# Kernel tuning notes

Measured on AMD Instinct MI355X. Metric: run time of the kernel, lower is better.

## Reference

```python
import math
import jax, jax.numpy as jnp
from jax import lax


D_MODEL = 1024
BATCH = 4
SEQ = 4096
DEPTH = 4
DEC_BATCH = 8
DEC_SEQ = 8192

N_MIXERS = 2
N_A_LAYERS = (DEPTH + 1) // 2
N_B_LAYERS = DEPTH // 2
CHUNK = 128
GMLP_WIDTH = D_MODEL
GMLP_GROUPS = 8
GMLP_GROUP_DIM = GMLP_WIDTH // GMLP_GROUPS
DIFF_HEADS = 8
DIFF_HEAD_DIM = D_MODEL // (2 * DIFF_HEADS)
DIFF_V_DIM = 2 * DIFF_HEAD_DIM
D_FF = 2816
CONV_WIDTH = 3
ROPE_THETA = 10000.0
NORM_EPS = 1e-6
SUBLN_EPS = 1e-5
BLOCK_Q = 128


def rmsnorm(x, g, eps=NORM_EPS):
    xf = x.astype(jnp.float32)
    y = xf * lax.rsqrt(jnp.mean(xf * xf, axis=-1, keepdims=True) + eps)
    return (y * g.astype(jnp.float32)).astype(x.dtype)


def rope(x):
    S, dh = x.shape[1], x.shape[-1]
    pos = jnp.arange(S, dtype=jnp.float32)
    inv_freq = ROPE_THETA ** (-jnp.arange(0, dh, 2, dtype=jnp.float32) / dh)
    ang = pos[:, None] * inv_freq[None, :]
    ang = jnp.concatenate([ang, ang], axis=-1)
    cos = jnp.cos(ang)[None, :, None, :].astype(x.dtype)
    sin = jnp.sin(ang)[None, :, None, :].astype(x.dtype)
    x1, x2 = jnp.split(x, 2, axis=-1)
    rot = jnp.concatenate([-x2, x1], axis=-1)
    return x * cos + rot * sin


def gmlp_mixer(h, w_in, v_gain, w_s, b_s, w_out):
    B, S, _ = h.shape
    z = jax.nn.gelu(h @ w_in)
    u, v = jnp.split(z, 2, axis=-1)
    v = rmsnorm(v, v_gain)
    v = v.reshape(B, S // CHUNK, CHUNK, GMLP_GROUPS, GMLP_GROUP_DIM)
    v = jnp.einsum('gpq,bcqgd->bcpgd', w_s, v) + b_s.T[None, None, :, :, None]
    y = u * v.reshape(B, S, GMLP_WIDTH)
    return y @ w_out


def diff_attention(h, w_qkv, lam_q1, lam_k1, lam_q2, lam_k2, subln_g, w_out, layer_idx):
    B, S, _ = h.shape
    H, dh = DIFF_HEADS, DIFF_HEAD_DIM
    q, k, v = jnp.split(h @ w_qkv, 3, axis=-1)
    q = rope(q.reshape(B, S, 2 * H, dh)).reshape(B, S, H, 2, dh)
    k = rope(k.reshape(B, S, 2 * H, dh)).reshape(B, S, H, 2, dh)
    v = v.reshape(B, S, H, DIFF_V_DIM)
    scale = dh ** -0.5
    lam_init = 0.8 - 0.6 * math.exp(-0.3 * layer_idx)
    f32 = jnp.float32
    lam = (jnp.exp(jnp.sum(lam_q1.astype(f32) * lam_k1.astype(f32)))
           - jnp.exp(jnp.sum(lam_q2.astype(f32) * lam_k2.astype(f32))) + lam_init)
    nb = S // BLOCK_Q
    qb = jnp.moveaxis(q.reshape(B, nb, BLOCK_Q, H, 2, dh), 1, 0)

    def block(qblk):
        s = jnp.einsum('bqhcd,bkhcd->bhcqk', qblk, k).astype(f32) * scale
        p = jax.nn.softmax(s, axis=-1)
        a = p[:, :, 0] - lam * p[:, :, 1]
        return jnp.einsum('bhqk,bkhe->bqhe', a.astype(v.dtype), v)

    o = lax.map(block, qb)
    o = jnp.moveaxis(o, 0, 1).reshape(B, S, H, DIFF_V_DIM)
    o = rmsnorm(o, subln_g, SUBLN_EPS) * (1.0 - lam_init)
    return o.reshape(B, S, H * DIFF_V_DIM) @ w_out


def conv_ffn(h, w_in, conv_w, conv_b, w_out):
    S = h.shape[1]
    a = h @ w_in
    half = CONV_WIDTH // 2
    ap = jnp.pad(a, ((0, 0), (half, half), (0, 0)))
    c = conv_b
    for t in range(CONV_WIDTH):
        c = c + ap[:, t:t + S] * conv_w[t]
    g, u = jnp.split(c, 2, axis=-1)
    return (jax.nn.silu(g) * u) @ w_out


def trunk(x, norm_mix, norm_ffn, norm_final,
          gmlp_w_in, gmlp_v_gain, gmlp_w_s, gmlp_b_s, gmlp_w_out,
          diff_w_qkv, diff_lam_q1, diff_lam_k1, diff_lam_q2, diff_lam_k2, diff_subln_g, diff_w_out,
          ffn_w_in, ffn_conv_w, ffn_conv_b, ffn_w_out):
    for i in range(DEPTH):
        h = rmsnorm(x, norm_mix[i])
        j = i // N_MIXERS
        if i % N_MIXERS == 0:
            x = x + gmlp_mixer(h, gmlp_w_in[j], gmlp_v_gain[j], gmlp_w_s[j], gmlp_b_s[j], gmlp_w_out[j])
        else:
            x = x + diff_attention(h, diff_w_qkv[j], diff_lam_q1[j], diff_lam_k1[j],
                                   diff_lam_q2[j], diff_lam_k2[j], diff_subln_g[j], diff_w_out[j], i)
        h = rmsnorm(x, norm_ffn[i])
        x = x + conv_ffn(h, ffn_w_in[i], ffn_conv_w[i], ffn_conv_b[i], ffn_w_out[i])
    return rmsnorm(x, norm_final)


def setup_inputs(seed: int = 0) -> dict:
    key = jax.random.key(seed)
    ks = jax.random.split(key, 24)
    f32 = jnp.float32
    nrm = lambda k, shape, s: (jax.random.normal(k, shape, f32) * s)
    res_scale = (2.0 * DEPTH) ** -0.5
    return {
        'x_prompt': nrm(ks[0], (BATCH, SEQ, D_MODEL), 1.0),
        'x_sample': nrm(ks[1], (DEC_BATCH, DEC_SEQ, D_MODEL), 1.0),
        'norm_mix': 1.0 + nrm(ks[2], (DEPTH, D_MODEL), 0.02),
        'norm_ffn': 1.0 + nrm(ks[3], (DEPTH, D_MODEL), 0.02),
        'norm_final': 1.0 + nrm(ks[4], (D_MODEL,), 0.02),
        'gmlp_w_in': nrm(ks[5], (N_A_LAYERS, D_MODEL, 2 * GMLP_WIDTH), D_MODEL ** -0.5),
        'gmlp_v_gain': 1.0 + nrm(ks[6], (N_A_LAYERS, GMLP_WIDTH), 0.02),
        'gmlp_w_s': nrm(ks[7], (N_A_LAYERS, GMLP_GROUPS, CHUNK, CHUNK), CHUNK ** -0.5),
        'gmlp_b_s': 1.0 + nrm(ks[8], (N_A_LAYERS, GMLP_GROUPS, CHUNK), 0.02),
        'gmlp_w_out': nrm(ks[9], (N_A_LAYERS, GMLP_WIDTH, D_MODEL), GMLP_WIDTH ** -0.5 * res_scale),
        'diff_w_qkv': nrm(ks[10], (N_B_LAYERS, D_MODEL, 3 * D_MODEL), D_MODEL ** -0.5),
        'diff_lam_q1': nrm(ks[11], (N_B_LAYERS, DIFF_HEAD_DIM), 0.1),
        'diff_lam_k1': nrm(ks[12], (N_B_LAYERS, DIFF_HEAD_DIM), 0.1),
        'diff_lam_q2': nrm(ks[13], (N_B_LAYERS, DIFF_HEAD_DIM), 0.1),
        'diff_lam_k2': nrm(ks[14], (N_B_LAYERS, DIFF_HEAD_DIM), 0.1),
        'diff_subln_g': 1.0 + nrm(ks[15], (N_B_LAYERS, DIFF_V_DIM), 0.02),
        'diff_w_out': nrm(ks[16], (N_B_LAYERS, D_MODEL, D_MODEL), D_MODEL ** -0.5 * res_scale),
        'ffn_w_in': nrm(ks[17], (DEPTH, D_MODEL, 2 * D_FF), D_MODEL ** -0.5),
        'ffn_conv_w': nrm(ks[18], (DEPTH, CONV_WIDTH, 2 * D_FF), CONV_WIDTH ** -0.5),
        'ffn_conv_b': nrm(ks[19], (DEPTH, 2 * D_FF), 0.01),
        'ffn_w_out': nrm(ks[20], (DEPTH, D_FF, D_MODEL), D_FF ** -0.5 * res_scale),
    }


def reference(x_prompt, x_sample, norm_mix, norm_ffn, norm_final,
              gmlp_w_in, gmlp_v_gain, gmlp_w_s, gmlp_b_s, gmlp_w_out,
              diff_w_qkv, diff_lam_q1, diff_lam_k1, diff_lam_q2, diff_lam_k2, diff_subln_g, diff_w_out,
              ffn_w_in, ffn_conv_w, ffn_conv_b, ffn_w_out):
    params = (norm_mix, norm_ffn, norm_final,
              gmlp_w_in, gmlp_v_gain, gmlp_w_s, gmlp_b_s, gmlp_w_out,
              diff_w_qkv, diff_lam_q1, diff_lam_k1, diff_lam_q2, diff_lam_k2, diff_subln_g, diff_w_out,
              ffn_w_in, ffn_conv_w, ffn_conv_b, ffn_w_out)
    y_prompt = trunk(x_prompt, *params)
    y_sample = trunk(x_sample, *params)
    return (y_prompt, y_sample)
```

## Files before the change

### kernel.hip

```cpp
#include <hip/hip_runtime.h>
#include <hip/hip_cooperative_groups.h>
#include <cmath>
#include <cstdio>
namespace cg = cooperative_groups;

typedef unsigned short bf16_t;
typedef short bf16x8 __attribute__((ext_vector_type(8)));
typedef float f32x16 __attribute__((ext_vector_type(16)));
typedef float f32x4 __attribute__((ext_vector_type(4)));
typedef float f32x2 __attribute__((ext_vector_type(2)));
typedef unsigned u32x4 __attribute__((ext_vector_type(4)));
typedef unsigned u32x2 __attribute__((ext_vector_type(2)));
typedef __bf16 bf16x2_t __attribute__((ext_vector_type(2)));

#define DI __device__ __forceinline__
#define MFMA(a, b, c) __builtin_amdgcn_mfma_f32_32x32x16_bf16((a), (b), (c), 0, 0, 0)
#define MFMA16(a, b, c) __builtin_amdgcn_mfma_f32_16x16x32_bf16((a), (b), (c), 0, 0, 0)
typedef f32x4 gacc_t[8][4];

constexpr int T = 81920, TP = 16384, D = 1024, NTH = 512;
constexpr int XB_LDS_OFF = 256 * 528 + 1024;
constexpr int LDS_BYTES = 256 * 528 + 1024 + 16;

constexpr size_t OFF_GIN = 0;
constexpr size_t OFF_GOUT = OFF_GIN + 2ull * 2048 * 1024 * 2;
constexpr size_t OFF_GS = OFF_GOUT + 2ull * 1024 * 1024 * 2;
constexpr size_t OFF_QKV = OFF_GS + 2ull * 8 * 128 * 128 * 2;
constexpr size_t OFF_DOUT = OFF_QKV + 2ull * 3072 * 1024 * 2;
constexpr size_t OFF_FIN = OFF_DOUT + 2ull * 1024 * 1024 * 2;
constexpr size_t OFF_FOUT = OFF_FIN + 4ull * 5632 * 1024 * 2;
constexpr size_t OFF_ROPE = OFF_FOUT + 4ull * 1024 * 2816 * 2;
constexpr size_t OFF_H = OFF_ROPE + 8192ull * 32 * 8;
constexpr size_t OFF_BIG = OFF_H + (size_t)T * 1024 * 2;
constexpr size_t OFF_HALO = OFF_BIG + (size_t)T * 3072 * 2;
constexpr size_t OFF_H2 = OFF_HALO + 320ull * 4 * 5632 * 2;
constexpr size_t OFF_SSQ = OFF_H2 + (size_t)T * 1024 * 2;
constexpr size_t OFF_BAR = OFF_SSQ + (size_t)T * 4 * 4;
constexpr size_t WS_END = OFF_BAR + 3456 * 4;
constexpr int RSTD_OFF = 256 * 528;

struct Params {
    const float* in[21];
    float* out;
    char* ws;
    float inv_freq[32];
};

DI unsigned pk2(float a, float b) { f32x2 v = {a, b}; bf16x2_t r = __builtin_convertvector(v, bf16x2_t); return __builtin_bit_cast(unsigned, r); }
DI bf16_t bf1(float a) { return (bf16_t)(pk2(a, 0.f) & 0xffffu); }
DI float bflo(unsigned w) { return __uint_as_float(w << 16); }
DI float bfhi(unsigned w) { return __uint_as_float(w & 0xffff0000u); }
DI float wave_sum(float v) {
#pragma unroll
    for (int o = 1; o < 64; o <<= 1) v += __shfl_xor(v, o);
    return v;
}
DI int crow(int i, int h) { return (i & 3) + 8 * (i >> 2) + 4 * h; }
DI int swz(int row, int chunk) { return row * 128 + ((chunk ^ ((row >> 1) & 7)) << 4); }
DI bf16x8 ldfrag(const char* lds, int row, int chunk) { return *(const bf16x8*)(lds + swz(row, chunk)); }
DI bool is_seq_start(int R) { return R < TP ? (R & 4095) == 0 : ((R - TP) & 8191) == 0; }

#define GAS __attribute__((address_space(1)))
#define LAS __attribute__((address_space(3)))
template <bool RSTD, bool SWAP>
DI void gemm_tile(gacc_t& acc, const bf16_t* __restrict__ A, int lda, const bf16_t* __restrict__ Bt, int ldb, int K,
                  char* lds, int tid, int wr, int wc, int lane, const float* ssq_row) {
#pragma unroll
    for (int m = 0; m < 8; ++m)
#pragma unroll
        for (int n = 0; n < 4; ++n)
#pragma unroll
            for (int j = 0; j < 4; ++j) acc[m][n][j] = 0.f;
    const int nk = K / 64;
    const int fr = lane & 15, fq = lane >> 4;
    const int srow = tid >> 3, sch = tid & 7;
    const int cl = sch ^ ((srow >> 1) & 7);
    const int wv = __builtin_amdgcn_readfirstlane(tid >> 6);
    const bf16_t* ap = A + (long)srow * lda + cl * 8;
    const bf16_t* bp = Bt + (long)srow * ldb + cl * 8;
    LAS char* l3 = (LAS char*)lds;
#define GEMM_ISSUE(KT, ST) do { \
        _Pragma("unroll") for (int i_ = 0; i_ < 4; ++i_) { \
            __builtin_amdgcn_global_load_lds((const GAS unsigned*)(ap + (long)(64 * i_) * lda + (KT) * 64), (LAS unsigned*)(l3 + (ST) * 65536 + i_ * 8192 + wv * 1024), 16, 0, 0); \
            __builtin_amdgcn_global_load_lds((const GAS unsigned*)(bp + (long)(64 * i_) * ldb + (KT) * 64), (LAS unsigned*)(l3 + (ST) * 65536 + 32768 + i_ * 8192 + wv * 1024), 16, 0, 0); \
        } } while (0)
    GEMM_ISSUE(0, 0);
    if (RSTD && tid < 256) {
        const f32x4 q = *(const f32x4*)ssq_row;
        ((float*)(lds + RSTD_OFF))[tid] = 1.0f / sqrtf(((q.x + q.y) + (q.z + q.w)) * (1.0f / 1024.0f) + 1e-6f);
    }
    asm volatile("s_waitcnt vmcnt(0)" ::: "memory");
    __syncthreads();
    for (int kt = 0; kt < nk; ++kt) {
        const char* cur = lds + (kt & 1) * 65536;
        if (kt + 1 < nk) GEMM_ISSUE(kt + 1, (kt + 1) & 1);
        bf16x8 bfr[2][4], afr[3];
#pragma unroll
        for (int n = 0; n < 4; ++n) bfr[0][n] = ldfrag(cur + 32768, wc * 64 + n * 16 + fr, fq);
        afr[0] = ldfrag(cur, wr * 128 + fr, fq);
        afr[1] = ldfrag(cur, wr * 128 + 16 + fr, fq);
#pragma unroll
        for (int idx = 0; idx < 16; ++idx) {
            const int ks = idx >> 3, m = idx & 7;
            if (idx < 14) afr[(idx + 2) % 3] = ldfrag(cur, wr * 128 + ((idx + 2) & 7) * 16 + fr, ((idx + 2) >> 3) * 4 + fq);
            if (ks == 0 && m >= 2 && m < 6) bfr[1][m - 2] = ldfrag(cur + 32768, wc * 64 + (m - 2) * 16 + fr, 4 + fq);
#pragma unroll
            for (int n = 0; n < 4; ++n) acc[m][n] = SWAP ? MFMA16(bfr[ks][n], afr[idx % 3], acc[m][n]) : MFMA16(afr[idx % 3], bfr[ks][n], acc[m][n]);
        }
        __builtin_amdgcn_sched_group_barrier(0x100, 6, 0);
#define GEMM_SG1() do { __builtin_amdgcn_sched_group_barrier(0x100, 1, 0); __builtin_amdgcn_sched_group_barrier(0x008, 4, 0); } while (0)
#define GEMM_SG2() do { __builtin_amdgcn_sched_group_barrier(0x100, 2, 0); __builtin_amdgcn_sched_group_barrier(0x008, 4, 0); } while (0)
        GEMM_SG1(); GEMM_SG1(); GEMM_SG2(); GEMM_SG2(); GEMM_SG2(); GEMM_SG2(); GEMM_SG1(); GEMM_SG1();
        GEMM_SG1(); GEMM_SG1(); GEMM_SG1(); GEMM_SG1(); GEMM_SG1(); GEMM_SG1();
        __builtin_amdgcn_sched_group_barrier(0x008, 8, 0);
        __builtin_amdgcn_sched_barrier(0);
        asm volatile("s_waitcnt vmcnt(0)" ::: "memory");
        __syncthreads();
    }
}

DI bool tile_order(int L, int nM, int nN, int& pm, int& pn) {
    const int nwg = nM * nN;
    if (L >= nwg) return false;
    int wgid = L;
    { const int q = nwg / 8, r = nwg % 8, xcd = wgid % 8, off = wgid / 8; wgid = (xcd < r ? xcd * (q + 1) : r * (q + 1) + (xcd - r) * q) + off; }
    const int nig = 8 * nN, gid = wgid / nig, fm = gid * 8, gsz = (nM - fm) < 8 ? (nM - fm) : 8;
    pm = fm + ((wgid % nig) % gsz); pn = (wgid % nig) / gsz;
    return true;
}

DI void store_tile_from_lds(const char* lds, bf16_t* dst, long ld, int tid) {
#pragma unroll
    for (int k = 0; k < 16; ++k) {
        const int id = tid + NTH * k, row = id >> 5, ch = id & 31;
        const u32x4 v = *(const u32x4*)(lds + row * 528 + ch * 16);
        *(u32x4*)(dst + (long)row * ld + ch * 8) = v;
    }
}
struct EpiGelu {
    static constexpr bool NEEDS_RSTD = true;
    static DI bool swap_tile(int) { return true; }
    bf16_t* z;
    DI void operator()(gacc_t& acc, int pm, int pn, char* lds, int tid, int wr, int wc, int lane) const {
        asm volatile("" : "+v"(tid), "+v"(lane));
        const int fr = lane & 15, fq = lane >> 4;
        char* lbase = lds + (wr * 128 + fr) * 528 + (wc * 64 + 4 * fq) * 2;
        const float* rl = (const float*)(lds + RSTD_OFF) + wr * 128 + fr;
#pragma unroll
        for (int m = 0; m < 8; ++m) {
            const float r = rl[m * 16];
#pragma unroll
            for (int n = 0; n < 4; ++n) {
                float g[4];
#pragma unroll
                for (int j = 0; j < 4; ++j) {
                    const float x = acc[m][n][j] * r;
                    const float u = 0.7978845608028654f * (x + 0.044715f * x * x * x);
                    const float e = __builtin_amdgcn_exp2f(-2.885390081777927f * u);
                    g[j] = x * __builtin_amdgcn_rcpf(1.0f + e);
                }
                u32x2 w; w.x = pk2(g[0], g[1]); w.y = pk2(g[2], g[3]);
                *(u32x2*)(lbase + m * 16 * 528 + n * 32) = w;
            }
            __builtin_amdgcn_sched_barrier(0);
        }
        __syncthreads();
        store_tile_from_lds(lds, z + (long)pm * 256 * 2048 + pn * 256, 2048, tid);
        __syncthreads();
    }
};
struct EpiResid {
    static constexpr bool NEEDS_RSTD = false;
    static DI bool swap_tile(int) { return true; }
    const bf16_t* xold; bf16_t* xnew; float* ssq;
    DI void operator()(gacc_t& acc, int pm, int pn, char* lds, int tid, int wr, int wc, int lane) const {
        asm volatile("" : "+v"(tid), "+v"(lane));
        const int fr = lane & 15, fq = lane >> 4, wid = tid >> 6;
        char* lbase = lds + (wr * 128 + fr) * 528 + (wc * 64 + 4 * fq) * 2;
#pragma unroll
        for (int m = 0; m < 8; ++m)
#pragma unroll
            for (int n = 0; n < 4; ++n) { u32x2 w; w.x = pk2(acc[m][n][0], acc[m][n][1]); w.y = pk2(acc[m][n][2], acc[m][n][3]); *(u32x2*)(lbase + m * 16 * 528 + n * 32) = w; }
        __builtin_amdgcn_sched_barrier(0);
        __syncthreads();
        __builtin_amdgcn_sched_barrier(0);
        const int g = lane >> 5, j32 = lane & 31;
#pragma unroll
        for (int ib = 0; ib < 4; ++ib) {
            __builtin_amdgcn_sched_barrier(0);
            u32x4 xv[4];
#pragma unroll
            for (int u = 0; u < 4; ++u) {
                const long row = (long)pm * 256 + (ib * 4 + u) * 16 + wid * 2 + g;
                xv[u] = *(const u32x4*)(xold + row * 1024 + pn * 256 + j32 * 8);
            }
#pragma unroll
            for (int u = 0; u < 4; ++u) {
                const int rloc = (ib * 4 + u) * 16 + wid * 2 + g;
                const long row = (long)pm * 256 + rloc;
                const u32x4 a = *(const u32x4*)(lds + rloc * 528 + j32 * 16);
                u32x4 w; float ss = 0.f;
#pragma unroll
                for (int e = 0; e < 4; ++e) {
                    w[e] = pk2(bflo(xv[u][e]) + bflo(a[e]), bfhi(xv[u][e]) + bfhi(a[e]));
                    const float b0 = bflo(w[e]), b1 = bfhi(w[e]);
                    ss += b0 * b0 + b1 * b1;
                }
                *(u32x4*)(xnew + row * 1024 + pn * 256 + j32 * 8) = w;
#pragma unroll
                for (int o = 1; o < 32; o <<= 1) ss += __shfl_xor(ss, o);
                if (j32 == 0) ssq[row * 4 + pn] = ss;
            }
        }
        __syncthreads();
    }
};
struct EpiQkv {
    static constexpr bool NEEDS_RSTD = true;
    static DI bool swap_tile(int) { return false; }
    bf16_t* qb; bf16_t* kb; bf16_t* vt; const f32x2* rope;
    DI void operator()(gacc_t& acc, int pm, int pn, char* lds, int tid, int wr, int wc, int lane) const {
        asm volatile("" : "+v"(tid), "+v"(lane));
        const int fr = lane & 15, fq = lane >> 4;
        const int col0 = pn * 256 + wc * 64;
        const int region = col0 >> 10, cr = col0 & 1023;
        const int R0 = pm * 256;
        const int t0 = R0 < TP ? (R0 & ~4095) : TP + ((R0 - TP) & ~8191);
        const int S = R0 < TP ? 4096 : 8192;
        const float* rl = (const float*)(lds + RSTD_OFF) + wr * 128 + 4 * fq;
        if (region < 2) {
            const float sc = region == 0 ? 0.18033688011112042f : 1.0f;
            char* lbase = lds + (wr * 128 + 4 * fq) * 528 + (wc * 64 + fr) * 2;
            const f32x2* rbase = rope + (R0 - t0 + wr * 128 + 4 * fq) * 32 + fr;
#pragma unroll
            for (int m = 0; m < 8; ++m) {
#pragma unroll
                for (int j = 0; j < 4; ++j) {
                    const int ro = m * 16 + j;
                    const float rs = rl[ro] * sc;
#pragma unroll
                    for (int n = 0; n < 2; ++n) {
                        const f32x2 cs = rbase[ro * 32 + n * 16];
                        const float x1 = acc[m][n][j], x2 = acc[m][n + 2][j];
                        const float o1 = (x1 * cs.x - x2 * cs.y) * rs, o2 = (x2 * cs.x + x1 * cs.y) * rs;
                        *(bf16_t*)(lbase + ro * 528 + n * 32) = bf1(o1); *(bf16_t*)(lbase + ro * 528 + n * 32 + 64) = bf1(o2);
                    }
                }
                __builtin_amdgcn_sched_barrier(0);
            }
        } else {
            const int head = cr >> 7;
            const int kbase = (R0 - t0) + wr * 128 + 8 * (fq & 1) + 4 * (fq >> 1);
#pragma unroll
            for (int n = 0; n < 4; ++n) {
                const int e = (cr & 127) + n * 16 + fr;
                bf16_t* vrow = vt + (long)t0 * 1024 + (long)(head * 128 + e) * S + kbase;
#pragma unroll
                for (int m = 0; m < 8; ++m) {
                    const float* rq = rl + m * 16;
                    u32x2 w;
                    w.x = pk2(acc[m][n][0] * rq[0], acc[m][n][1] * rq[1]); w.y = pk2(acc[m][n][2] * rq[2], acc[m][n][3] * rq[3]);
                    *(u32x2*)(vrow + (m >> 1) * 32 + 16 * (m & 1)) = w;
                }
                __builtin_amdgcn_sched_barrier(0);
            }
        }
        if (pn < 8) {
            __syncthreads();
            store_tile_from_lds(lds, (pn < 4 ? qb : kb) + (long)R0 * 1024 + (pn & 3) * 256, 1024, tid);
            __syncthreads();
        }
    }
};
struct EpiFfn {
    static constexpr bool NEEDS_RSTD = true;
    static DI bool swap_tile(int) { return true; }
    const float* cw; const float* cb; bf16_t* act; bf16_t* halo;
    DI void operator()(gacc_t& acc, int pm, int pn, char* lds, int tid, int wr, int wc, int lane) const {
        asm volatile("" : "+v"(tid), "+v"(lane));
        const int fr = lane & 15, fq = lane >> 4;
        constexpr int RS = 528;
        const float* rl = (const float*)(lds + RSTD_OFF) + wr * 128 + fr;
        {
            char* lbase = lds + (wr * 128 + fr) * RS + (wc * 64 + 4 * fq) * 2;
            bf16_t* hrow = halo + (long)(pm * 4) * 5632 + pn * 256 + wc * 64 + 4 * fq;
#pragma unroll
            for (int m = 0; m < 8; ++m) {
                const float r = rl[m * 16];
#pragma unroll
                for (int n = 0; n < 4; ++n) {
                    u32x2 w; w.x = pk2(acc[m][n][0] * r, acc[m][n][1] * r); w.y = pk2(acc[m][n][2] * r, acc[m][n][3] * r);
                    *(u32x2*)(lbase + m * 16 * RS + n * 32) = w;
                    if (m == 0 && wr == 0 && fr < 2) *(u32x2*)(hrow + fr * 5632 + n * 16) = w;
                    if (m == 7 && wr == 1 && fr >= 14) *(u32x2*)(hrow + (fr - 12) * 5632 + n * 16) = w;
                }
            }
        }
        __syncthreads();
        const int cgp = tid & 15, rs = tid >> 4;
        const int jg = pn * 128 + cgp * 8;
        float wg[3][8], wu[3][8], bg[8], bu[8];
#pragma unroll
        for (int t = 0; t < 3; ++t) {
            const f32x4 a0 = *(const f32x4*)(cw + t * 5632 + jg), a1 = *(const f32x4*)(cw + t * 5632 + jg + 4);
            const f32x4 b0 = *(const f32x4*)(cw + t * 5632 + 2816 + jg), b1 = *(const f32x4*)(cw + t * 5632 + 2816 + jg + 4);
#pragma unroll
            for (int e = 0; e < 4; ++e) { wg[t][e] = a0[e]; wg[t][4 + e] = a1[e]; wu[t][e] = b0[e]; wu[t][4 + e] = b1[e]; }
        }
        {
            const f32x4 a0 = *(const f32x4*)(cb + jg), a1 = *(const f32x4*)(cb + jg + 4);
            const f32x4 b0 = *(const f32x4*)(cb + 2816 + jg), b1 = *(const f32x4*)(cb + 2816 + jg + 4);
#pragma unroll
            for (int e = 0; e < 4; ++e) { bg[e] = a0[e]; bg[4 + e] = a1[e]; bu[e] = b0[e]; bu[4 + e] = b1[e]; }
        }
        const char* gbase = lds + ((cgp >> 2) * 64 + (cgp & 3) * 8) * 2;
        const int R0 = pm * 256;
        const bool first = is_seq_start(R0), last = is_seq_start(R0 + 256);
        float pg[8], pu[8], cg_[8], cu[8];
        const int r0 = rs * 8;
        auto ldrow = [&](int row, float (&g)[8], float (&u)[8]) {
            if (row < 0 || row > 255) {
#pragma unroll
                for (int e = 0; e < 8; ++e) { g[e] = 0.f; u[e] = 0.f; }
            } else {
                const u32x4 a = *(const u32x4*)(gbase + row * RS), b = *(const u32x4*)(gbase + row * RS + 64);
                g[0] = bflo(a.x); g[1] = bfhi(a.x); g[2] = bflo(a.y); g[3] = bfhi(a.y); g[4] = bflo(a.z); g[5] = bfhi(a.z); g[6] = bflo(a.w); g[7] = bfhi(a.w);
                u[0] = bflo(b.x); u[1] = bfhi(b.x); u[2] = bflo(b.y); u[3] = bfhi(b.y); u[4] = bflo(b.z); u[5] = bfhi(b.z); u[6] = bflo(b.w); u[7] = bfhi(b.w);
            }
        };
        ldrow(r0 - 1, pg, pu);
        ldrow(r0, cg_, cu);
#pragma unroll
        for (int rr = 0; rr < 8; ++rr) {
            const int row = r0 + rr;
            float ng[8], nu[8];
            ldrow(row + 1, ng, nu);
            float o[8];
#pragma unroll
            for (int e = 0; e < 8; ++e) {
                const float g = bg[e] + wg[0][e] * pg[e] + wg[1][e] * cg_[e] + wg[2][e] * ng[e];
                const float u = bu[e] + wu[0][e] * pu[e] + wu[1][e] * cu[e] + wu[2][e] * nu[e];
                const float sg = g * __builtin_amdgcn_rcpf(1.0f + __builtin_amdgcn_exp2f(-1.4426950408889634f * g));
                o[e] = sg * u;
            }
            const bool skip = (row == 0 && !first) || (row == 255 && !last);
            if (!skip) {
                u32x4 w; w.x = pk2(o[0], o[1]); w.y = pk2(o[2], o[3]); w.z = pk2(o[4], o[5]); w.w = pk2(o[6], o[7]);
                *(u32x4*)(act + (long)(R0 + row) * 2816 + jg) = w;
            }
#pragma unroll
            for (int e = 0; e < 8; ++e) { pg[e] = cg_[e]; pu[e] = cu[e]; cg_[e] = ng[e]; cu[e] = nu[e]; }
        }
        __syncthreads();
    }
};

template <class Epi>
DI void gemm_phase(const bf16_t* A, int lda, const bf16_t* Bt, int ldb, int N, int K, const Epi& epi, const float* ssq, char* lds, int tid) {
    asm volatile("" : "+v"(tid));
    const int wid = tid >> 6, lane = tid & 63, wr = wid >> 2, wc = wid & 3;
    const int nM = T / 256, nN = N / 256;
    for (int it = 0;; ++it) {
        int pm, pn;
        if (!tile_order(it * (int)gridDim.x + (int)blockIdx.x, nM, nN, pm, pn)) break;
        if (Epi::NEEDS_RSTD) __syncthreads();
        gacc_t acc;
        if (Epi::swap_tile(pn)) gemm_tile<Epi::NEEDS_RSTD, true>(acc, A + (long)pm * 256 * lda, lda, Bt + (long)pn * 256 * ldb, ldb, K, lds, tid, wr, wc, lane, ssq + (long)(pm * 256 + (tid & 255)) * 4);
        else gemm_tile<Epi::NEEDS_RSTD, false>(acc, A + (long)pm * 256 * lda, lda, Bt + (long)pn * 256 * ldb, ldb, K, lds, tid, wr, wc, lane, ssq + (long)(pm * 256 + (tid & 255)) * 4);
        epi(acc, pm, pn, lds, tid, wr, wc, lane);
    }
}

DI void convert_T(const float* __restrict__ W, int K, int N, bf16_t* __restrict__ Wt, bool permute, const float* __restrict__ gain, char* lds, int tid) {
    asm volatile("" : "+v"(tid));
    float* tile = (float*)lds;
    const int nnb = N / 64, ntiles = (K / 64) * nnb;
    for (int it = blockIdx.x; it < ntiles; it += gridDim.x) {
        const int k0 = (it / nnb) * 64, n0 = (it % nnb) * 64;
#pragma unroll
        for (int i = 0; i < 8; ++i) { const int idx = tid + NTH * i, kr = idx >> 6, nc = idx & 63; tile[kr * 65 + nc] = W[(long)(k0 + kr) * N + n0 + nc]; }
        __syncthreads();
#pragma unroll
        for (int i = 0; i < 8; ++i) {
            const int idx = tid + NTH * i, nr = idx >> 6, kc = idx & 63; const int n = n0 + nr; int nd = n;
            if (permute) { if (n < 2816) nd = (n >> 5) * 64 + (n & 31); else { const int j = n - 2816; nd = (j >> 5) * 64 + 32 + (j & 31); } }
            Wt[(long)nd * K + k0 + kc] = bf1(tile[kc * 65 + nr] * (gain ? gain[k0 + kc] : 1.0f));
        }
        __syncthreads();
    }
}

template <bool FINAL>
DI void norm_rows(const float* src0, const float* src1, const float* __restrict__ g, bf16_t* dst, float* fdst, float* copy, int wid, int lane) {
    asm volatile("" : "+v"(wid), "+v"(lane));
    for (int row = blockIdx.x * 8 + wid; row < T; row += gridDim.x * 8) {
        const float* xr = row < TP ? src0 + (long)row * 1024 : src1 + (long)(row - TP) * 1024;
        f32x4 v[4]; float ss = 0.f;
#pragma unroll
        for (int j = 0; j < 4; ++j) { v[j] = ((const f32x4*)xr)[lane + 64 * j]; ss += (v[j].x * v[j].x + v[j].y * v[j].y) + (v[j].z * v[j].z + v[j].w * v[j].w); }
        ss = wave_sum(ss);
        const float rstd = 1.0f / sqrtf(ss * (1.0f / 1024.0f) + 1e-6f);
#pragma unroll
        for (int j = 0; j < 4; ++j) {
            if (copy) ((f32x4*)(copy + (long)row * 1024))[lane + 64 * j] = v[j];
            const f32x4 gg = ((const f32x4*)g)[lane + 64 * j];
            const f32x4 o = v[j] * rstd * gg;
            if (FINAL) ((f32x4*)(fdst + (long)row * 1024))[lane + 64 * j] = o;
            else { u32x2 w; w.x = pk2(o.x, o.y); w.y = pk2(o.z, o.w); ((u32x2*)(dst + (long)row * 1024))[lane + 64 * j] = w; }
        }
    }
}

DI void final_norm(const bf16_t* __restrict__ xb, const float* __restrict__ g, float* __restrict__ out, int wid, int lane) {
    asm volatile("" : "+v"(wid), "+v"(lane));
    for (int row = blockIdx.x * 8 + wid; row < T; row += gridDim.x * 8) {
        const u32x4 a = *(const u32x4*)(xb + (long)row * 1024 + lane * 16), b = *(const u32x4*)(xb + (long)row * 1024 + lane * 16 + 8);
        float v[16];
#pragma unroll
        for (int e = 0; e < 4; ++e) { v[2 * e] = bflo(a[e]); v[2 * e + 1] = bfhi(a[e]); v[8 + 2 * e] = bflo(b[e]); v[8 + 2 * e + 1] = bfhi(b[e]); }
        float ss = 0.f;
#pragma unroll
        for (int e = 0; e < 16; ++e) ss += v[e] * v[e];
        ss = wave_sum(ss);
        const float rstd = 1.0f / sqrtf(ss * (1.0f / 1024.0f) + 1e-6f);
#pragma unroll
        for (int q = 0; q < 4; ++q) {
            const f32x4 gg = *(const f32x4*)(g + lane * 16 + q * 4);
            f32x4 o; o.x = v[4 * q] * rstd * gg.x; o.y = v[4 * q + 1] * rstd * gg.y; o.z = v[4 * q + 2] * rstd * gg.z; o.w = v[4 * q + 3] * rstd * gg.w;
            *(f32x4*)(out + (long)row * 1024 + lane * 16 + q * 4) = o;
        }
    }
}

DI void spatial_phase(const bf16_t* __restrict__ z, const bf16_t* __restrict__ wsb, const float* __restrict__ vgain, const float* __restrict__ bs,
                      bf16_t* __restrict__ y, char* lds, int tid, int wid, int lane) {
    float* srstd = (float*)(lds + 65536);
    char* la = lds; char* lb = lds + 32768;
    for (int unit = blockIdx.x; unit < T / 64; unit += gridDim.x) {
        asm volatile("" : "+v"(tid)); wid = tid >> 6; lane = tid & 63;
        const int l31 = lane & 31, hh = lane >> 5;
        const int wr = wid >> 1, wc = wid & 1;
        const long t0 = (long)(unit >> 1) * 128;
        const int g0 = (unit & 1) * 4;
#pragma unroll
        for (int rb = 0; rb < 4; ++rb) {
            u32x4 va[4], vb[4];
#pragma unroll
            for (int r = 0; r < 4; ++r) {
                const bf16_t* vr = z + (t0 + wid * 16 + rb * 4 + r) * 2048 + 1024 + lane * 16;
                va[r] = *(const u32x4*)vr; vb[r] = *(const u32x4*)(vr + 8);
            }
#pragma unroll
            for (int r = 0; r < 4; ++r) {
                float ss = 0.f;
#pragma unroll
                for (int e = 0; e < 4; ++e) { const float x0 = bflo(va[r][e]), x1 = bfhi(va[r][e]), x2 = bflo(vb[r][e]), x3 = bfhi(vb[r][e]); ss += (x0 * x0 + x1 * x1) + (x2 * x2 + x3 * x3); }
                ss = wave_sum(ss);
                if (lane == 0) srstd[wid * 16 + rb * 4 + r] = 1.0f / sqrtf(ss * (1.0f / 1024.0f) + 1e-6f);
            }
        }
        __syncthreads();
        for (int g = g0; g < g0 + 4; ++g) {
#pragma unroll
            for (int i = 0; i < 4; ++i) {
                const int id = tid + NTH * i, row = id >> 4, ch = id & 15;
                const u32x4 w = *(const u32x4*)(wsb + (long)(g * 128 + row) * 128 + ch * 8);
                *(u32x4*)(la + (ch >> 3) * 16384 + swz(row, ch & 7)) = w;
                const int q = row, d0 = ch * 8;
                const u32x4 vv = *(const u32x4*)(z + (t0 + q) * 2048 + 1024 + g * 128 + d0);
                const float rsq = srstd[q];
                const f32x4 g0 = *(const f32x4*)(vgain + g * 128 + d0), g1 = *(const f32x4*)(vgain + g * 128 + d0 + 4);
                float vals[8];
                vals[0] = bflo(vv.x) * rsq * g0.x; vals[1] = bfhi(vv.x) * rsq * g0.y; vals[2] = bflo(vv.y) * rsq * g0.z; vals[3] = bfhi(vv.y) * rsq * g0.w;
                vals[4] = bflo(vv.z) * rsq * g1.x; vals[5] = bfhi(vv.z) * rsq * g1.y; vals[6] = bflo(vv.w) * rsq * g1.z; vals[7] = bfhi(vv.w) * rsq * g1.w;
                char* dstb = lb + (q >> 6) * 16384 + (q & 7) * 2;
                const int qc = (q & 63) >> 3;
#pragma unroll
                for (int e = 0; e < 8; ++e) *(bf16_t*)(dstb + swz(d0 + e, qc)) = bf1(vals[e]);
            }
            __syncthreads();
            f32x16 acc[2];
#pragma unroll
            for (int n = 0; n < 2; ++n)
#pragma unroll
                for (int i = 0; i < 16; ++i) acc[n][i] = 0.f;
#pragma unroll
            for (int kh = 0; kh < 2; ++kh)
#pragma unroll
                for (int s = 0; s < 4; ++s) {
                    const bf16x8 af = ldfrag(la + kh * 16384, wr * 32 + l31, 2 * s + hh);
#pragma unroll
                    for (int n = 0; n < 2; ++n) { const bf16x8 bfr = ldfrag(lb + kh * 16384, wc * 64 + n * 32 + l31, 2 * s + hh); acc[n] = MFMA(af, bfr, acc[n]); }
                }
#pragma unroll
            for (int n = 0; n < 2; ++n)
#pragma unroll
                for (int i = 0; i < 16; ++i) {
                    const int p = wr * 32 + crow(i, hh), d = wc * 64 + n * 32 + l31;
                    const float val = acc[n][i] + bs[g * 128 + p];
                    const float uu = bflo((unsigned)z[(t0 + p) * 2048 + g * 128 + d]);
                    y[(t0 + p) * 1024 + g * 128 + d] = bf1(uu * val);
                }
            __syncthreads();
        }
    }
}

DI void attn_phase(const bf16_t* __restrict__ qb, const bf16_t* __restrict__ kb, const bf16_t* __restrict__ vt, bf16_t* __restrict__ ob,
                   const float* lq1, const float* lk1, const float* lq2, const float* lk2, const float* __restrict__ subg, float lam_init,
                   char* lds, int tid, int wid, int lane) {
    asm volatile("" : "+v"(tid)); wid = tid >> 6; lane = tid & 63;
    const int c = wid & 1, qs = wid >> 1, l31 = lane & 31, hh = lane >> 5;
    const float d1 = wave_sum(lq1[lane] * lk1[lane]), d2 = wave_sum(lq2[lane] * lk2[lane]);
    const float lam = expf(d1) - expf(d2) + lam_init;
    const int srow = tid >> 3, sch = tid & 7;
    const int wv = __builtin_amdgcn_readfirstlane(tid >> 6);
    LAS char* l3 = (LAS char*)lds;
    for (int u = blockIdx.x; u < 5120; u += gridDim.x) {
        int seq, head, qblk;
        if (u < 4096) { const int r = u >> 8, b = u & 255, x = b & 7, lb = b >> 3, p = (r >> 1) * 8 + x; seq = 4 + (p >> 3); head = p & 7; qblk = (r & 1) * 32 + lb; }
        else { const int v = u - 4096, r = v >> 8, b = v & 255, x = b & 7, lb = b >> 3, p = r * 8 + x; seq = p >> 3; head = p & 7; qblk = lb; }
        const int S = seq < 4 ? 4096 : 8192;
        const long t0 = seq < 4 ? (long)seq * 4096 : (long)TP + (long)(seq - 4) * 8192;
        const long qrow_t = t0 + qblk * 128 + qs * 32 + l31;
        bf16x8 qf[4];
        {
            const bf16_t* qrow = qb + qrow_t * 1024 + (head * 2 + c) * 64 + 8 * hh;
#pragma unroll
            for (int s = 0; s < 4; ++s) qf[s] = *(const bf16x8*)(qrow + 16 * s);
        }
        const int cl = sch ^ ((srow >> 1) & 7);
        const bf16_t* kp = kb + (t0 + srow) * 1024 + head * 128 + cl * 8;
        const bf16_t* vp = vt + t0 * 1024 + ((long)head * 128 + srow) * S + cl * 8;
        const int nkt = S / 64;
#define ATT_ISSUE(KT, ST) do { const int kt_ = (KT) < nkt ? (KT) : nkt - 1; LAS char* st_ = l3 + (ST) * 32768 + wv * 1024; \
            const bf16_t* kq_ = kp + (long)kt_ * 64 * 1024; const bf16_t* vq_ = vp + kt_ * 64; \
            __builtin_amdgcn_global_load_lds((const GAS unsigned*)kq_, (LAS unsigned*)st_, 16, 0, 0); \
            __builtin_amdgcn_global_load_lds((const GAS unsigned*)(kq_ + 64), (LAS unsigned*)(st_ + 8192), 16, 0, 0); \
            __builtin_amdgcn_global_load_lds((const GAS unsigned*)vq_, (LAS unsigned*)(st_ + 16384), 16, 0, 0); \
            __builtin_amdgcn_global_load_lds((const GAS unsigned*)(vq_ + (long)64 * S), (LAS unsigned*)(st_ + 24576), 16, 0, 0); } while (0)
        ATT_ISSUE(0, 0); ATT_ISSUE(1, 1); ATT_ISSUE(2, 2);
        f32x16 oacc[4];
#pragma unroll
        for (int ef = 0; ef < 4; ++ef)
#pragma unroll
            for (int i = 0; i < 16; ++i) oacc[ef][i] = 0.f;
        float l_run = 0.f;
        f32x16 negm;
#pragma unroll
        for (int i = 0; i < 16; ++i) negm[i] = 0.f;
        for (int kt = 0; kt < nkt; ++kt) {
            asm volatile("s_waitcnt vmcnt(8)" ::: "memory");
            asm volatile("s_waitcnt lgkmcnt(0)" ::: "memory"); __builtin_amdgcn_s_barrier();
            ATT_ISSUE(kt + 3, (kt + 3) & 3);
            const char* cur = lds + (kt & 3) * 32768;
            const char* kl = cur + c * 8192; const char* vl = cur + 16384;
            f32x16 sacc[2];
            {
                bf16x8 kfr[2][4];
#pragma unroll
                for (int kf = 0; kf < 2; ++kf)
#pragma unroll
                    for (int s = 0; s < 4; ++s) kfr[kf][s] = ldfrag(kl, kf * 32 + l31, 2 * s + hh);
#pragma unroll
                for (int kf = 0; kf < 2; ++kf) {
                    sacc[kf] = MFMA(kfr[kf][0], qf[0], negm);
#pragma unroll
                    for (int s = 1; s < 4; ++s) sacc[kf] = MFMA(kfr[kf][s], qf[s], sacc[kf]);
                }
            }
            bf16x8 vf[2][4];
#pragma unroll
            for (int ef = 0; ef < 4; ++ef) vf[0][ef] = ldfrag(vl, ef * 32 + l31, hh);
            __builtin_amdgcn_sched_group_barrier(0x100, 4, 0);
// ... 329 lines not shown
```

Before: 17.81 ms.

## Stage V transpose through LDS and swap QKV tile fragment orientation

The QKV projection epilogue now uses the swapped tile orientation, so each lane holds consecutive columns for a row. RoPE tables are read with wider vector loads and results are written to LDS as packed words. The V region no longer scatters 8-byte pieces straight to the transposed global buffer. It is staged in LDS, then each thread gathers a column and writes 16-byte contiguous runs along the sequence axis. This is meant to cut uncoalesced global stores, at the cost of an extra barrier and scattered 2-byte LDS reads for V tiles.

```diff
diff --git a/kernel.hip b/kernel.hip
--- a/kernel.hip
+++ b/kernel.hip
@@ -217,59 +217,69 @@
 };
 struct EpiQkv {
     static constexpr bool NEEDS_RSTD = true;
-    static DI bool swap_tile(int) { return false; }
+    static DI bool swap_tile(int) { return true; }
     bf16_t* qb; bf16_t* kb; bf16_t* vt; const f32x2* rope;
     DI void operator()(gacc_t& acc, int pm, int pn, char* lds, int tid, int wr, int wc, int lane) const {
         asm volatile("" : "+v"(tid), "+v"(lane));
         const int fr = lane & 15, fq = lane >> 4;
-        const int col0 = pn * 256 + wc * 64;
-        const int region = col0 >> 10, cr = col0 & 1023;
         const int R0 = pm * 256;
         const int t0 = R0 < TP ? (R0 & ~4095) : TP + ((R0 - TP) & ~8191);
         const int S = R0 < TP ? 4096 : 8192;
-        const float* rl = (const float*)(lds + RSTD_OFF) + wr * 128 + 4 * fq;
-        if (region < 2) {
-            const float sc = region == 0 ? 0.18033688011112042f : 1.0f;
-            char* lbase = lds + (wr * 128 + 4 * fq) * 528 + (wc * 64 + fr) * 2;
-            const f32x2* rbase = rope + (R0 - t0 + wr * 128 + 4 * fq) * 32 + fr;
+        char* lbase = lds + (wr * 128 + fr) * 528 + (wc * 64 + 4 * fq) * 2;
+        const float* rlt = (const float*)(lds + RSTD_OFF) + wr * 128 + fr;
+        if (pn < 8) {
+            const float sc = pn < 4 ? 0.18033688011112042f : 1.0f;
+            const f32x2* rbase = rope + (R0 - t0 + wr * 128 + fr) * 32 + 4 * fq;
 #pragma unroll
             for (int m = 0; m < 8; ++m) {
-#pragma unroll
-                for (int j = 0; j < 4; ++j) {
-                    const int ro = m * 16 + j;
-                    const float rs = rl[ro] * sc;
-#pragma unroll
-                    for (int n = 0; n < 2; ++n) {
-                        const f32x2 cs = rbase[ro * 32 + n * 16];
+                const float rs = rlt[m * 16] * sc;
+#pragma unroll
+                for (int n = 0; n < 2; ++n) {
+                    const f32x4 c01 = *(const f32x4*)(rbase + m * 16 * 32 + n * 16), c23 = *(const f32x4*)(rbase + m * 16 * 32 + n * 16 + 2);
+                    const float cs_[4] = {c01.x, c01.z, c23.x, c23.z}, sn_[4] = {c01.y, c01.w, c23.y, c23.w};
+                    float o1[4], o2[4];
+#pragma unroll
+                    for (int j = 0; j < 4; ++j) {
                         const float x1 = acc[m][n][j], x2 = acc[m][n + 2][j];
-                        const float o1 = (x1 * cs.x - x2 * cs.y) * rs, o2 = (x2 * cs.x + x1 * cs.y) * rs;
-                        *(bf16_t*)(lbase + ro * 528 + n * 32) = bf1(o1); *(bf16_t*)(lbase + ro * 528 + n * 32 + 64) = bf1(o2);
+                        o1[j] = (x1 * cs_[j] - x2 * sn_[j]) * rs; o2[j] = (x2 * cs_[j] + x1 * sn_[j]) * rs;
                     }
+                    u32x2 w1, w2; w1.x = pk2(o1[0], o1[1]); w1.y = pk2(o1[2], o1[3]); w2.x = pk2(o2[0], o2[1]); w2.y = pk2(o2[2], o2[3]);
+                    *(u32x2*)(lbase + m * 16 * 528 + n * 32) = w1; *(u32x2*)(lbase + m * 16 * 528 + n * 32 + 64) = w2;
                 }
                 __builtin_amdgcn_sched_barrier(0);
             }
         } else {
-            const int head = cr >> 7;
-            const int kbase = (R0 - t0) + wr * 128 + 8 * (fq & 1) + 4 * (fq >> 1);
-#pragma unroll
-            for (int n = 0; n < 4; ++n) {
-                const int e = (cr & 127) + n * 16 + fr;
-                bf16_t* vrow = vt + (long)t0 * 1024 + (long)(head * 128 + e) * S + kbase;
-#pragma unroll
-                for (int m = 0; m < 8; ++m) {
-                    const float* rq = rl + m * 16;
-                    u32x2 w;
-                    w.x = pk2(acc[m][n][0] * rq[0], acc[m][n][1] * rq[1]); w.y = pk2(acc[m][n][2] * rq[2], acc[m][n][3] * rq[3]);
-                    *(u32x2*)(vrow + (m >> 1) * 32 + 16 * (m & 1)) = w;
+#pragma unroll
+            for (int m = 0; m < 8; ++m) {
+                const float r = rlt[m * 16];
+#pragma unroll
+                for (int n = 0; n < 4; ++n) { u32x2 w; w.x = pk2(acc[m][n][0] * r, acc[m][n][1] * r); w.y = pk2(acc[m][n][2] * r, acc[m][n][3] * r); *(u32x2*)(lbase + m * 16 * 528 + n * 32) = w; }
+            }
+        }
+        __syncthreads();
+        if (pn < 8) {
+            store_tile_from_lds(lds, (pn < 4 ? qb : kb) + (long)R0 * 1024 + (pn & 3) * 256, 1024, tid);
+        } else {
+            const int e = tid & 255, gh = tid >> 8;
+            const int cr = (pn - 8) * 256 + e, head = cr >> 7;
+            bf16_t* vrow = vt + (long)t0 * 1024 + (long)(head * 128 + (cr & 127)) * S + (R0 - t0);
+            const char* col = lds + e * 2;
+#pragma unroll
+            for (int g = 0; g < 4; ++g) {
+                const int grp = gh * 4 + g;
+                unsigned w[16];
+#pragma unroll
+                for (int pp = 0; pp < 16; ++pp) {
+                    const int p0 = 2 * pp, p1 = 2 * pp + 1;
+                    const int k0 = 16 * (p0 >> 4) + 8 * ((p0 >> 2) & 1) + 4 * ((p0 >> 3) & 1) + (p0 & 3), k1 = 16 * (p1 >> 4) + 8 * ((p1 >> 2) & 1) + 4 * ((p1 >> 3) & 1) + (p1 & 3);
+                    const unsigned lo = *(const bf16_t*)(col + (grp * 32 + k0) * 528), hi = *(const bf16_t*)(col + (grp * 32 + k1) * 528);
+                    w[pp] = lo | (hi << 16);
                 }
-                __builtin_amdgcn_sched_barrier(0);
-            }
-        }
-        if (pn < 8) {
-            __syncthreads();
-            store_tile_from_lds(lds, (pn < 4 ? qb : kb) + (long)R0 * 1024 + (pn & 3) * 256, 1024, tid);
-            __syncthreads();
-        }
+#pragma unroll
+                for (int q = 0; q < 4; ++q) { u32x4 o; o.x = w[4 * q]; o.y = w[4 * q + 1]; o.z = w[4 * q + 2]; o.w = w[4 * q + 3]; *(u32x4*)(vrow + grp * 32 + q * 8) = o; }
+            }
+        }
+        __syncthreads();
     }
 };
 struct EpiFfn {
```

New measurement: 17.67 ms. No clear change (-0.8%).
